# Kernel optimization log

Measured on AMD Instinct MI355X. Metric: run time of the kernel, lower is better.

The kernel has to match this reference:

```python
"""Hybrid bidirectional encoder trunk: DEPTH post-norm (DeepNorm) layers.

Each layer:
  token-mix sublayer: one combined input projection of the residual stream feeds three
  parallel branches -- (A) short gated depthwise-conv mixer, (B) differential attention with
  a shared T5 relative-position bias, (C) cross-attention into fixed memory tokens. Each branch
  is projected to D_MODEL, the branches are merged by per-channel sigmoid gates computed from
  the input, and one output projection follows. x <- LN(alpha*x + mix(x)).
  channel-mix sublayer: squared-ReLU MLP. x <- LN(alpha*x + mlp(x)).

Inputs: x (BATCH, SEQ, D_MODEL), mem (BATCH, MEM_LEN, D_MODEL), per-layer weights stacked on a
leading DEPTH axis, rel_bias (REL_BUCKETS, DIFF_HEADS) shared by all layers.
Output: (BATCH, SEQ, D_MODEL).
"""
import math
import jax, jax.numpy as jnp
from jax import lax
import numpy as np

D_MODEL = 1024
BATCH = 8
SEQ = 2048
DEPTH = 4

MEM_LEN = 256
CONV_WIDTH = D_MODEL
CONV_K = 3
DIFF_HEADS = 8
DIFF_DK = 64
DIFF_DV = 2 * DIFF_DK
DIFF_Q = DIFF_HEADS * 2 * DIFF_DK
DIFF_V = DIFF_HEADS * DIFF_DV
MEM_HEADS = 4
MEM_DH = 256
MEM_W = MEM_HEADS * MEM_DH
N_BRANCH = 3
D_FF = 4 * D_MODEL
REL_BUCKETS = 32
REL_MAX_DIST = 128
Q_BLOCK = 128
LN_EPS = 1e-5
DEEPNORM_ALPHA = (2 * DEPTH) ** 0.25
DEEPNORM_BETA = (8 * DEPTH) ** -0.25
IN_GROUPS = [CONV_WIDTH, CONV_WIDTH, CONV_WIDTH, DIFF_Q, DIFF_Q, DIFF_V, MEM_W, N_BRANCH * D_MODEL]
N_IN = sum(IN_GROUPS)
IN_SPLITS = [int(v) for v in np.cumsum(IN_GROUPS)[:-1]]


def layer_norm(x, g, b):
    xf = x.astype(jnp.float32)
    mu = jnp.mean(xf, axis=-1, keepdims=True)
    var = jnp.mean(jnp.square(xf - mu), axis=-1, keepdims=True)
    return ((xf - mu) * lax.rsqrt(var + LN_EPS) * g + b).astype(x.dtype)


def rms_norm(x, g):
    xf = x.astype(jnp.float32)
    return (xf * lax.rsqrt(jnp.mean(xf * xf, axis=-1, keepdims=True) + LN_EPS) * g).astype(x.dtype)


def t5_bucket(rel):
    nb = REL_BUCKETS // 2
    max_exact = nb // 2
    ret = (rel > 0).astype(jnp.int32) * nb
    n = jnp.abs(rel)
    nf = jnp.maximum(n, 1).astype(jnp.float32)
    large = max_exact + (jnp.log(nf / max_exact) / math.log(REL_MAX_DIST / max_exact)
                         * (nb - max_exact)).astype(jnp.int32)
    large = jnp.minimum(large, nb - 1)
    return ret + jnp.where(n < max_exact, n, large)


def diff_attention(q1, q2, k1, k2, v, rel_bias, lam):
    B, S, H, DK = q1.shape
    nblk = S // Q_BLOCK
    scale = DIFF_DK ** -0.5
    qb1 = (q1 * scale).reshape(B, nblk, Q_BLOCK, H, DK).transpose(1, 0, 2, 3, 4)
    qb2 = (q2 * scale).reshape(B, nblk, Q_BLOCK, H, DK).transpose(1, 0, 2, 3, 4)
    kpos = jnp.arange(S, dtype=jnp.int32)

    def one_block(args):
        i, qa, qb = args
        qpos = i * Q_BLOCK + jnp.arange(Q_BLOCK, dtype=jnp.int32)
        bucket = t5_bucket(kpos[None, :] - qpos[:, None])
        bias = jnp.take(rel_bias, bucket, axis=0).transpose(2, 0, 1).astype(jnp.float32)
        s1 = jnp.einsum('bqhd,bkhd->bhqk', qa, k1).astype(jnp.float32) + bias[None]
        s2 = jnp.einsum('bqhd,bkhd->bhqk', qb, k2).astype(jnp.float32) + bias[None]
        p = jax.nn.softmax(s1, axis=-1) - lam * jax.nn.softmax(s2, axis=-1)
        return jnp.einsum('bhqk,bkhd->bqhd', p.astype(v.dtype), v)

    out = lax.map(one_block, (jnp.arange(nblk, dtype=jnp.int32), qb1, qb2))
    return out.transpose(1, 0, 2, 3, 4).reshape(B, S, H, v.shape[-1])


def token_mix(x, mem, w_in, b_gate, conv_w, w_conv_out, lam_p, subln_g, w_diff_out,
              rel_bias, w_mem_kv, w_mem_out, w_o, lam_init):
    B, S, D = x.shape
    proj = x @ w_in
    c_h, c_b, c_c, dq, dk, dv, mq, gl = jnp.split(proj, IN_SPLITS, axis=-1)

    y = lax.conv_general_dilated(c_c * c_h, conv_w[:, None, :].astype(x.dtype), (1,),
                                 [(CONV_K // 2, CONV_K // 2)],
                                 dimension_numbers=('NWC', 'WIO', 'NWC'),
                                 feature_group_count=CONV_WIDTH)
    out_a = (c_b * y) @ w_conv_out

    lf = lam_p.astype(jnp.float32)
    lam = (jnp.exp(jnp.sum(lf[0] * lf[1])) - jnp.exp(jnp.sum(lf[2] * lf[3])) + lam_init)
    q = dq.reshape(B, S, DIFF_HEADS, 2, DIFF_DK)
    k = dk.reshape(B, S, DIFF_HEADS, 2, DIFF_DK)
    v = dv.reshape(B, S, DIFF_HEADS, DIFF_DV)
    att = diff_attention(q[..., 0, :], q[..., 1, :], k[..., 0, :], k[..., 1, :], v, rel_bias, lam)
    att = rms_norm(att, subln_g) * (1.0 - lam_init)
    out_b = att.reshape(B, S, DIFF_V) @ w_diff_out

    mk, mv = jnp.split(mem @ w_mem_kv, 2, axis=-1)
    mk = mk.reshape(B, -1, MEM_HEADS, MEM_DH)
    mv = mv.reshape(B, -1, MEM_HEADS, MEM_DH)
    mqh = mq.reshape(B, S, MEM_HEADS, MEM_DH) * (MEM_DH ** -0.5)
    s = jnp.einsum('bqhd,bkhd->bhqk', mqh, mk).astype(jnp.float32)
    p = jax.nn.softmax(s, axis=-1)
    o = jnp.einsum('bhqk,bkhd->bqhd', p.astype(mv.dtype), mv).reshape(B, S, MEM_W)
    out_c = o @ w_mem_out

    g = jax.nn.sigmoid((gl + b_gate).astype(jnp.float32)).astype(x.dtype)
    ga, gb, gc = jnp.split(g, N_BRANCH, axis=-1)
    merged = ga * out_a + gb * out_b + gc * out_c
    return merged @ w_o


def setup_inputs(seed: int = 0) -> dict:
    key = jax.random.key(seed)
    ks = jax.random.split(key, 20)
    L, D = DEPTH, D_MODEL
    nrm = lambda k, shp: jax.random.normal(k, shp, dtype=jnp.float32)
    return {
        'x': nrm(ks[0], (BATCH, SEQ, D)),
        'mem': nrm(ks[1], (BATCH, MEM_LEN, D)),
        'w_in': nrm(ks[2], (L, D, N_IN)) * D ** -0.5,
        'b_gate': 0.1 * nrm(ks[3], (L, N_BRANCH * D)),
        'conv_w': nrm(ks[4], (L, CONV_K, CONV_WIDTH)) * CONV_K ** -0.5,
        'w_conv_out': nrm(ks[5], (L, CONV_WIDTH, D)) * CONV_WIDTH ** -0.5,
        'diff_lambda': 0.1 * nrm(ks[6], (L, 4, DIFF_DK)),
        'subln_g': 1.0 + 0.1 * nrm(ks[7], (L, DIFF_DV)),
        'w_diff_out': nrm(ks[8], (L, DIFF_V, D)) * DIFF_V ** -0.5,
        'rel_bias': 0.5 * nrm(ks[9], (REL_BUCKETS, DIFF_HEADS)),
        'w_mem_kv': nrm(ks[10], (L, D, 2 * MEM_W)) * D ** -0.5,
        'w_mem_out': nrm(ks[11], (L, MEM_W, D)) * MEM_W ** -0.5,
        'w_o': nrm(ks[12], (L, D, D)) * (D ** -0.5 * DEEPNORM_BETA),
        'ln1_g': 1.0 + 0.1 * nrm(ks[13], (L, D)),
        'ln1_b': 0.1 * nrm(ks[14], (L, D)),
        'w_mlp1': nrm(ks[15], (L, D, D_FF)) * D ** -0.5,
        'w_mlp2': nrm(ks[16], (L, D_FF, D)) * (D_FF ** -0.5 * DEEPNORM_BETA),
        'ln2_g': 1.0 + 0.1 * nrm(ks[17], (L, D)),
        'ln2_b': 0.1 * nrm(ks[18], (L, D)),
    }


def reference(x, mem, w_in, b_gate, conv_w, w_conv_out, diff_lambda, subln_g, w_diff_out,
              rel_bias, w_mem_kv, w_mem_out, w_o, ln1_g, ln1_b, w_mlp1, w_mlp2, ln2_g, ln2_b):
    for l in range(DEPTH):
        lam_init = 0.8 - 0.6 * math.exp(-0.3 * l)
        h = token_mix(x, mem, w_in[l], b_gate[l], conv_w[l], w_conv_out[l], diff_lambda[l],
                      subln_g[l], w_diff_out[l], rel_bias, w_mem_kv[l], w_mem_out[l], w_o[l],
                      lam_init)
        x = layer_norm(DEEPNORM_ALPHA * x + h, ln1_g[l], ln1_b[l])
        f = jnp.square(jax.nn.relu(x @ w_mlp1[l])) @ w_mlp2[l]
        x = layer_norm(DEEPNORM_ALPHA * x + f, ln2_g[l], ln2_b[l])
    return x
```

## Files before the change

### kernel.hip

```cpp
#include <hip/hip_runtime.h>
#include <hip/hip_cooperative_groups.h>
#include <cstdio>
#include <cstdint>
namespace cg = cooperative_groups;
namespace pg8 {
#define PG8_LAS __attribute__((address_space(3)))
typedef unsigned short bf16_t;
typedef short bf16x8 __attribute__((ext_vector_type(8)));
typedef float f32x4 __attribute__((ext_vector_type(4)));
typedef unsigned u32x4 __attribute__((ext_vector_type(4)));
constexpr int BM = 256, BK = 64, HALF = 128, HTB = HALF * BK * 2  , STAGE_BYTES = 8 * HTB, NXCD = 8, WGM = 8;

__host__ __device__ __forceinline__ int lds_byte(int r, int c) { const int st = (r >> 4) * 2 + (c >> 5), rr = r & 15, cc = c & 31, ob = rr * 64 + cc * 2; return st * 1024 + (ob ^ (((ob >> 9) & 1) << 5)); }
__host__ __device__ __forceinline__ void stage_rc(int b, int& R, int& C) { const int st = b / 1024, sb = b % 1024, swz = sb ^ (((sb >> 9) & 1) << 5); R = (st >> 1) * 16 + swz / 64; C = (st & 1) * 32 + (swz % 64) / 2; }
__host__ __device__ __forceinline__ int perm32(int rho) { const int n = rho >> 4, i = rho & 15; return 8 * (i >> 2) + 4 * n + (i & 3); }

struct Unit { int pm, pn; };
struct Gemm { const bf16_t* A; const bf16_t* Bt; int M, N, K; };

struct StaticOrder {
    int nM, nN, nwg, G, c;
    __host__ __device__ void init(int M, int N, int G_, int c_) { nM = M / BM; nN = N / BM; nwg = nM * nN; G = G_; c = c_; }
    __host__ __device__ bool next(int i, Unit& u) const {
        const long L = (long)i * G + c; if (L >= nwg) return false;
// ... 223 lines not shown
#undef PG8_BAR
#undef PG8_SCHED
}
}

constexpr int D_MODEL = 1024, BATCH = 8, SEQ = 2048, DEPTH = 4, MEM_LEN = 256, NIN = 10240, D_FF = 4096;
constexpr int M_TOK = BATCH * SEQ;
constexpr int COL_CH = 0, COL_CB = 1024, COL_CC = 2048, COL_DQ = 3072, COL_DK = 4096, COL_DV = 5120, COL_MQ = 6144, COL_GL = 7168;
constexpr float LN_EPS = 1e-5f, LOG2E = 1.4426950408889634f;
constexpr float DN_ALPHA = 1.681792830507429f;
constexpr int MKV_LD = DEPTH * 2048;

namespace att {
using bf16 = unsigned short;
using bf16x8 = __attribute__((ext_vector_type(8))) short;
using s16x4  = __attribute__((ext_vector_type(4))) short;
using f32x16 = __attribute__((ext_vector_type(16))) float;
using u32x4  = __attribute__((ext_vector_type(4))) unsigned;
constexpr int KVBLK = 64;
constexpr int SHM_T = 16384;
constexpr int LDS_WS = 65536, LDS_TBL = 65536 + 2048, LDS_MISC = 65536 + 2048 + 1280;
#define KSWZ(row, colB) ((row) * 256 + ((colB) ^ (((row) & 7) << 4)))
#define SBAR() __builtin_amdgcn_sched_barrier(0)
constexpr float THR = 8.f;
__device__ __forceinline__ int crow(int r, int hi) { return (r & 3) + 8 * (r >> 2) + 4 * hi; }
__device__ __forceinline__ unsigned cvtpk(float lo, float hi) { unsigned r; asm volatile("v_cvt_pk_bf16_f32 %0, %1, %2" : "=v"(r) : "v"(lo), "v"(hi)); return r; }
__device__ __forceinline__ bf16x8 ld8(const bf16* p) { return *reinterpret_cast<const bf16x8*>(p); }

__device__ __forceinline__ int t5_bucket(int rel) {
  const int n = rel < 0 ? -rel : rel; int v;
  if (n < 8) v = n; else if (n < 12) v = 8; else if (n < 16) v = 9; else if (n < 23) v = 10; else if (n < 32) v = 11; else if (n < 46) v = 12; else if (n < 64) v = 13; else if (n < 91) v = 14; else v = 15;
  return (rel > 0 ? 16 : 0) + v;
}
__device__ __forceinline__ void add_bias(f32x16& p0, f32x16& p1, int key0, int qw0, int r32, int hi, const float* tbl) {
  const int dmin = key0 - qw0 - 31, dmax = key0 + 63 - qw0;
  if (dmin >= 128) { const float c = tbl[256];
#pragma unroll
    for (int r = 0; r < 16; ++r) { p0[r] += c; p1[r] += c; } }
  else if (dmax <= -128) { const float c = tbl[0];
#pragma unroll
    for (int r = 0; r < 16; ++r) { p0[r] += c; p1[r] += c; } }
  else { const int base = key0 - qw0 - r32 + 128 + 4 * hi;
#pragma unroll
    for (int r = 0; r < 16; ++r) { const int d = base + (r & 3) + 8 * (r >> 2); const int i0 = min(max(d, 0), 256), i1 = min(max(d + 32, 0), 256); p0[r] += tbl[i0]; p1[r] += tbl[i1]; } }
}
__device__ __forceinline__ void partialSM(f32x16& p0, f32x16& p1, float& m_reg, float& mn, float& alpha) {
  float pmax = p0[0];
#pragma unroll
  for (int r = 1; r < 16; ++r) pmax = fmaxf(pmax, p0[r]);
#pragma unroll
  for (int r = 0; r < 16; ++r) pmax = fmaxf(pmax, p1[r]);
  { auto rr = __builtin_amdgcn_permlane32_swap(__float_as_uint(pmax), __float_as_uint(pmax), false, false);
    pmax = fmaxf(__uint_as_float(rr[0]), __uint_as_float(rr[1])); }
  if (__builtin_expect(__all(pmax - m_reg <= THR), 1)) { mn = m_reg; alpha = 1.f; }
  else { mn = fmaxf(m_reg, pmax); alpha = __builtin_amdgcn_exp2f(m_reg - mn); m_reg = mn; }
#pragma unroll
  for (int r = 0; r < 16; ++r) { p0[r] -= mn; p1[r] -= mn; }
#pragma unroll
  for (int r = 0; r < 16; ++r) p0[r] = __builtin_amdgcn_exp2f(p0[r]);
}
#define PK4(P, BASE, OUT) do { unsigned a0 = cvtpk(P[BASE + 0], P[BASE + 1]), a1 = cvtpk(P[BASE + 2], P[BASE + 3]);   \
    unsigned b0 = cvtpk(P[BASE + 4], P[BASE + 5]), b1 = cvtpk(P[BASE + 6], P[BASE + 7]);                              \
    auto r0 = __builtin_amdgcn_permlane32_swap(a0, b0, false, false); auto r1 = __builtin_amdgcn_permlane32_swap(a1, b1, false, false); \
    u32x4 w = {r0[0], r1[0], r0[1], r1[1]}; OUT = *reinterpret_cast<bf16x8*>(&w); } while (0)
__device__ __forceinline__ void finishSM(f32x16& p0, f32x16& p1, float alpha, float& l_reg, bf16x8& pa0, bf16x8& pa1, bf16x8& pa2, bf16x8& pa3) {
#pragma unroll
  for (int r = 0; r < 16; ++r) p1[r] = __builtin_amdgcn_exp2f(p1[r]);
  float ps = 0;
#pragma unroll
  for (int r = 0; r < 16; ++r) ps += p0[r];
#pragma unroll
  for (int r = 0; r < 16; ++r) ps += p1[r];
  { auto rr = __builtin_amdgcn_permlane32_swap(__float_as_uint(ps), __float_as_uint(ps), false, false);
    ps = __uint_as_float(rr[0]) + __uint_as_float(rr[1]); }
  l_reg = l_reg * alpha + ps;
  PK4(p0, 0, pa0); PK4(p0, 8, pa1); PK4(p1, 0, pa2); PK4(p1, 8, pa3);
}
template <int NS, bool ZERO> __device__ __forceinline__ void qkt(f32x16& p0, f32x16& p1, const char* Ks, const bf16x8* qr, int cb0, int r32, int hi) {
  if (ZERO) { p0 = f32x16{}; p1 = f32x16{}; }
#pragma unroll
  for (int d0 = 0; d0 < NS; ++d0) { const int cb = cb0 + (d0 * 16 + hi * 8) * 2;
    bf16x8 b0 = *reinterpret_cast<const bf16x8*>(Ks + KSWZ(r32, cb));
    bf16x8 b1 = *reinterpret_cast<const bf16x8*>(Ks + KSWZ(32 + r32, cb));
    p0 = __builtin_amdgcn_mfma_f32_32x32x16_bf16(b0, qr[d0], p0, 0, 0, 0);
    p1 = __builtin_amdgcn_mfma_f32_32x32x16_bf16(b1, qr[d0], p1, 0, 0, 0); }
}
__device__ __forceinline__ int v_st(int k, int c) { const int kk = (k & ~0xC) | ((k & 4) << 1) | ((k & 8) >> 1); return ((kk >> 3) * 4 + (c >> 5)) * 512 + ((kk & 7) * 32 + (c & 31)) * 2; }
__device__ __forceinline__ int v_rd_base(int lane) { return ((lane & 3) << 3) | (((lane >> 2) & 3) << 6) | (((lane >> 4) & 1) << 5) | (((lane >> 5) & 1) << 8); }
constexpr int v_rd_off(int d0, int ks, int half) { return d0 * 512 + ks * 4096 + half * 2048; }
template <int OFF> __device__ __forceinline__ s16x4 tr_read(int vb) {
  s16x4 r; asm volatile("ds_read_b64_tr_b16 %0, %1 offset:%2" : "=&v"(r) : "v"(vb), "i"(OFF) : "memory"); return r;
}
template <int D0> __device__ __forceinline__ void pv_one(f32x16& od, int vb, bf16x8 pa0, bf16x8 pa1, bf16x8 pa2, bf16x8 pa3) {
  const s16x4 l0 = tr_read<v_rd_off(D0, 0, 0)>(vb), h0 = tr_read<v_rd_off(D0, 0, 1)>(vb), l1 = tr_read<v_rd_off(D0, 1, 0)>(vb), h1 = tr_read<v_rd_off(D0, 1, 1)>(vb);
  const s16x4 l2 = tr_read<v_rd_off(D0, 2, 0)>(vb), h2 = tr_read<v_rd_off(D0, 2, 1)>(vb), l3 = tr_read<v_rd_off(D0, 3, 0)>(vb), h3 = tr_read<v_rd_off(D0, 3, 1)>(vb);
  asm volatile("s_waitcnt lgkmcnt(0)" ::: "memory"); SBAR();
#define PKV(L, H) (bf16x8){L[0], L[1], L[2], L[3], H[0], H[1], H[2], H[3]}
  od = __builtin_amdgcn_mfma_f32_32x32x16_bf16(pa0, PKV(l0, h0), od, 0, 0, 0);
  od = __builtin_amdgcn_mfma_f32_32x32x16_bf16(pa1, PKV(l1, h1), od, 0, 0, 0);
  od = __builtin_amdgcn_mfma_f32_32x32x16_bf16(pa2, PKV(l2, h2), od, 0, 0, 0);
  od = __builtin_amdgcn_mfma_f32_32x32x16_bf16(pa3, PKV(l3, h3), od, 0, 0, 0);
#undef PKV
}
__device__ __forceinline__ void pv_d0(f32x16* o, int vb, bf16x8 pa0, bf16x8 pa1, bf16x8 pa2, bf16x8 pa3) {
  pv_one<0>(o[0], vb, pa0, pa1, pa2, pa3); pv_one<1>(o[1], vb, pa0, pa1, pa2, pa3); pv_one<2>(o[2], vb, pa0, pa1, pa2, pa3); pv_one<3>(o[3], vb, pa0, pa1, pa2, pa3);
}

__device__ __forceinline__ void diff_unit(const bf16* __restrict__ proj, bf16* __restrict__ att_out, int b, int h, int qb, float lam, float post,
                                          const float* __restrict__ subln_g, const float* __restrict__ rel_bias, char* lds) {
  int tid = threadIdx.x; asm volatile("" : "+v"(tid));
  const int wid = __builtin_amdgcn_readfirstlane(tid >> 6), lane = tid & 63, r32 = lane & 31, hi = lane >> 5, map = wid >> 2, wq = wid & 3;
  char* V_lds = lds; char* K_lds = lds + 2 * SHM_T;
  float* ws = (float*)(lds + LDS_WS) + wid * 64; float* li_l = ws; float* al_l = ws + 32;
  float* tbl = (float*)(lds + LDS_TBL);
  if (tid < 257) tbl[tid] = rel_bias[t5_bucket(tid - 128) * 8 + h] * LOG2E;
  const long tok0 = (long)b * SEQ;
  const bf16* Qw = proj + (tok0 + qb * 128 + wq * 32 + r32) * NIN + COL_DQ + h * 128 + map * 64 + hi * 8;
  const bf16* Kh = proj + tok0 * NIN + COL_DK + h * 128;
  const bf16* Vh = proj + tok0 * NIN + COL_DV + h * 128;
  float m_reg = -1e30f, l_reg = 0; f32x16 o[4] = {}; bf16x8 qr[4];
#pragma unroll
  for (int d0 = 0; d0 < 4; ++d0) qr[d0] = ld8(Qw + d0 * 16);
  const int sr = tid >> 4, sc = (tid & 15) * 8, vst0 = v_st(sr, sc), vst1 = v_st(32 + sr, sc);
  const int vb0 = (int)(uintptr_t)V_lds + v_rd_base(lane);
  const int qw0 = qb * 128 + wq * 32, cbm = map * 128;
  struct { bf16x8 vs0, vs1, ks0, ks1; } sr_[2];
#define SLOAD(i, k0) do { sr_[i].vs0 = ld8(&Vh[(long)((k0) + sr) * NIN + sc]); sr_[i].vs1 = ld8(&Vh[(long)((k0) + 32 + sr) * NIN + sc]); \
    sr_[i].ks0 = ld8(&Kh[(long)((k0) + sr) * NIN + sc]); sr_[i].ks1 = ld8(&Kh[(long)((k0) + 32 + sr) * NIN + sc]); } while (0)
#define SWRITE(bb, i) do { *(bf16x8*)(V_lds + (bb) * SHM_T + vst0) = sr_[i].vs0;          \
    *(bf16x8*)(V_lds + (bb) * SHM_T + vst1) = sr_[i].vs1; const int kc = sc * 2;               \
    *(bf16x8*)(K_lds + (bb) * SHM_T + KSWZ(sr, kc)) = sr_[i].ks0;                       \
    *(bf16x8*)(K_lds + (bb) * SHM_T + KSWZ(32 + sr, kc)) = sr_[i].ks1; } while (0)
#define SWAIT() asm volatile("s_waitcnt vmcnt(4)" ::: "memory")
#define RESC(a) do { if (__any((a) < 1.f)) { if (hi == 0) al_l[r32] = (a); asm volatile("s_waitcnt lgkmcnt(0)" ::: "memory"); \
    _Pragma("unroll") for (int d = 0; d < 4; ++d) _Pragma("unroll") for (int r = 0; r < 16; ++r) o[d][r] *= al_l[crow(r, hi)]; } } while (0)
  f32x16 pA0, pA1, pB0, pB1; float mnA, mnB, alA, alB; bf16x8 pa0, pa1, pa2, pa3; constexpr int NT = SEQ / KVBLK;
  SLOAD(0, 0); asm volatile("s_waitcnt vmcnt(0)" ::: "memory"); SWRITE(0, 0); __syncthreads();
  qkt<4, true>(pA0, pA1, K_lds, qr, cbm, r32, hi); add_bias(pA0, pA1, 0, qw0, r32, hi, tbl); partialSM(pA0, pA1, m_reg, mnA, alA);
  SLOAD(1, KVBLK); SLOAD(0, 2 * KVBLK);
  SWAIT(); SWRITE(1, 1); __syncthreads();
  for (int j = 1; j + 1 < NT; j += 2) {
    SBAR(); qkt<4, true>(pB0, pB1, K_lds + SHM_T, qr, cbm, r32, hi);
    finishSM(pA0, pA1, alA, l_reg, pa0, pa1, pa2, pa3); SBAR();
    SLOAD(1, (j + 2) * KVBLK); SBAR();
    pv_d0(o, vb0, pa0, pa1, pa2, pa3); add_bias(pB0, pB1, j * KVBLK, qw0, r32, hi, tbl); partialSM(pB0, pB1, m_reg, mnB, alB);
    __syncthreads(); SWAIT(); SWRITE(0, 0);
    RESC(alB); __syncthreads();
    SBAR(); qkt<4, true>(pA0, pA1, K_lds, qr, cbm, r32, hi);
    finishSM(pB0, pB1, alB, l_reg, pa0, pa1, pa2, pa3); SBAR();
    if (j + 3 < NT) SLOAD(0, (j + 3) * KVBLK); SBAR();
    pv_d0(o, vb0 + SHM_T, pa0, pa1, pa2, pa3); add_bias(pA0, pA1, (j + 1) * KVBLK, qw0, r32, hi, tbl); partialSM(pA0, pA1, m_reg, mnA, alA);
    __syncthreads(); SWAIT(); SWRITE(1, 1);
    RESC(alA); __syncthreads();
  }
  SBAR(); qkt<4, true>(pB0, pB1, K_lds + SHM_T, qr, cbm, r32, hi);
  finishSM(pA0, pA1, alA, l_reg, pa0, pa1, pa2, pa3); SBAR();
  pv_d0(o, vb0, pa0, pa1, pa2, pa3); add_bias(pB0, pB1, (NT - 1) * KVBLK, qw0, r32, hi, tbl); partialSM(pB0, pB1, m_reg, mnB, alB);
  __syncthreads(); RESC(alB);
  finishSM(pB0, pB1, alB, l_reg, pa0, pa1, pa2, pa3); SBAR();
  pv_d0(o, vb0 + SHM_T, pa0, pa1, pa2, pa3);
  if (hi == 0) li_l[r32] = l_reg; asm volatile("s_waitcnt lgkmcnt(0)" ::: "memory");
  float rli[16];
#pragma unroll
  for (int r = 0; r < 16; ++r) rli[r] = __builtin_amdgcn_rcpf(li_l[crow(r, hi)]);
#pragma unroll
  for (int d0 = 0; d0 < 4; ++d0)
#pragma unroll
    for (int r = 0; r < 16; ++r) o[d0][r] *= rli[r];
  __syncthreads();
  float* X = (float*)lds;
  if (map == 1) {
#pragma unroll
    for (int d0 = 0; d0 < 4; ++d0)
#pragma unroll
      for (int r = 0; r < 16; ++r) X[((wq * 4 + d0) * 16 + r) * 64 + lane] = o[d0][r];
  }
  __syncthreads();
  if (map == 0) {
    float rs[16];
#pragma unroll
    for (int r = 0; r < 16; ++r) { float ss = 0.f;
#pragma unroll
      for (int d0 = 0; d0 < 4; ++d0) { o[d0][r] -= lam * X[((wq * 4 + d0) * 16 + r) * 64 + lane]; ss += o[d0][r] * o[d0][r]; }
      ss += __shfl_xor(ss, 1); ss += __shfl_xor(ss, 2); ss += __shfl_xor(ss, 4); ss += __shfl_xor(ss, 8); ss += __shfl_xor(ss, 16);
      rs[r] = post / sqrtf(ss * (1.f / 128.f) + LN_EPS); }
    bf16* Ow = att_out + (tok0 + qb * 128 + wq * 32) * D_MODEL + h * 128 + r32;
#pragma unroll
    for (int d0 = 0; d0 < 4; ++d0) { const float g = subln_g[d0 * 32 + r32];
#pragma unroll
      for (int r = 0; r < 16; ++r) Ow[(long)crow(r, hi) * D_MODEL + d0 * 32] = (bf16)(cvtpk(o[d0][r] * rs[r] * g, 0.f) & 0xffffu); }
  }
  __syncthreads();
#undef SLOAD
#undef SWRITE
#undef SWAIT
#undef RESC
}

__device__ __forceinline__ void mem_unit(const bf16* __restrict__ proj, const bf16* __restrict__ mkv, bf16* __restrict__ memo, int b, int h, int qb, char* lds) {
  int tid = threadIdx.x; asm volatile("" : "+v"(tid));
  const int wid = __builtin_amdgcn_readfirstlane(tid >> 6), lane = tid & 63, r32 = lane & 31, hi = lane >> 5;
  float* ws = (float*)(lds + LDS_WS) + wid * 64; float* li_l = ws;
  const long tok0 = (long)b * SEQ;
  const bf16* Qw = proj + (tok0 + qb * 256 + wid * 32 + r32) * NIN + COL_MQ + h * 256 + hi * 8;
  const bf16* Kb = mkv + (long)(b * MEM_LEN) * MKV_LD + h * 256;
  const bf16* Vb = Kb + 1024;
  const int sr = tid >> 4, sc = (tid & 15) * 8, vst0 = v_st(sr, sc), vst1 = v_st(32 + sr, sc), kst0 = KSWZ(sr, sc * 2), kst1 = KSWZ(32 + sr, sc * 2);
  const int vb0 = (int)(uintptr_t)lds + v_rd_base(lane);
  f32x16 s[4][2]; bf16x8 qr[8]; bf16x8 g0, g1;
#define MLOAD(st) do { const bf16* src_ = ((st) < 8 ? Kb : Vb) + (long)(((st) & 3) * 64 + sr) * MKV_LD + (((st) >> 2) & 1) * 128 + sc; g0 = ld8(src_); g1 = ld8(src_ + 32L * MKV_LD); } while (0)
#define MWRITE(st) do { char* dst_ = lds + ((st) & 1) * SHM_T; if ((st) < 8) { *(bf16x8*)(dst_ + kst0) = g0; *(bf16x8*)(dst_ + kst1) = g1; } else { *(bf16x8*)(dst_ + vst0) = g0; *(bf16x8*)(dst_ + vst1) = g1; } } while (0)
  MLOAD(0); MWRITE(0); __syncthreads();
#pragma unroll
  for (int st = 0; st < 8; ++st) {
    MLOAD(st + 1);
    if ((st & 3) == 0) {
#pragma unroll
      for (int d0 = 0; d0 < 8; ++d0) qr[d0] = ld8(Qw + (st >> 2) * 128 + d0 * 16); }
    if (st < 4) qkt<8, true>(s[st & 3][0], s[st & 3][1], lds + (st & 1) * SHM_T, qr, 0, r32, hi);
    else        qkt<8, false>(s[st & 3][0], s[st & 3][1], lds + (st & 1) * SHM_T, qr, 0, r32, hi);
    MWRITE(st + 1); __syncthreads();
  }
  float mx = s[0][0][0];
#pragma unroll
  for (int kt = 0; kt < 4; ++kt)
#pragma unroll
    for (int j = 0; j < 2; ++j)
#pragma unroll
      for (int r = 0; r < 16; ++r) mx = fmaxf(mx, s[kt][j][r]);
  { auto rr = __builtin_amdgcn_permlane32_swap(__float_as_uint(mx), __float_as_uint(mx), false, false); mx = fmaxf(__uint_as_float(rr[0]), __uint_as_float(rr[1])); }
  float ps = 0.f;
#pragma unroll
  for (int kt = 0; kt < 4; ++kt)
#pragma unroll
    for (int j = 0; j < 2; ++j)
#pragma unroll
      for (int r = 0; r < 16; ++r) { const float e = __builtin_amdgcn_exp2f(s[kt][j][r] - mx); s[kt][j][r] = e; ps += e; }
  { auto rr = __builtin_amdgcn_permlane32_swap(__float_as_uint(ps), __float_as_uint(ps), false, false); ps = __uint_as_float(rr[0]) + __uint_as_float(rr[1]); }
  if (hi == 0) li_l[r32] = ps; asm volatile("s_waitcnt lgkmcnt(0)" ::: "memory");
  float rli[16];
#pragma unroll
  for (int r = 0; r < 16; ++r) rli[r] = __builtin_amdgcn_rcpf(li_l[crow(r, hi)]);
  bf16x8 pa[4][4];
#pragma unroll
  for (int kt = 0; kt < 4; ++kt) { PK4(s[kt][0], 0, pa[kt][0]); PK4(s[kt][0], 8, pa[kt][1]); PK4(s[kt][1], 0, pa[kt][2]); PK4(s[kt][1], 8, pa[kt][3]); }
  bf16* Ow = memo + (tok0 + qb * 256 + wid * 32) * D_MODEL + h * 256 + r32;
  f32x16 o[4] = {};
#pragma unroll
  for (int st = 8; st < 16; ++st) {
    if (st + 1 < 16) MLOAD(st + 1);
    pv_d0(o, vb0 + (st & 1) * SHM_T, pa[st & 3][0], pa[st & 3][1], pa[st & 3][2], pa[st & 3][3]);
    if ((st & 3) == 3) {
#pragma unroll
      for (int d0 = 0; d0 < 4; ++d0)
#pragma unroll
        for (int r = 0; r < 16; ++r) { Ow[(long)crow(r, hi) * D_MODEL + ((st >> 2) & 1) * 128 + d0 * 32] = (bf16)(cvtpk(o[d0][r] * rli[r], 0.f) & 0xffffu); o[d0][r] = 0.f; } }
    if (st + 1 < 16) MWRITE(st + 1);
    __syncthreads();
  }
#undef MLOAD
#undef MWRITE
}
#undef PK4
#undef SBAR
}

#define LAS __attribute__((address_space(3)))
typedef unsigned short bf16;
typedef unsigned v4u __attribute__((ext_vector_type(4)));
typedef float f32x4 __attribute__((ext_vector_type(4)));
constexpr int NWAVES = 8, LDS_BYTES = 147456;
constexpr size_t MiB = 1u << 20;
constexpr size_t WS_WIN = 1 * MiB;
constexpr size_t WS_WOTH = 21 * MiB;
constexpr size_t WOTH_STRIDE = 24 * MiB, WO_OFF = 6 * MiB, W1_OFF = 8 * MiB, W2_OFF = 16 * MiB;
constexpr size_t WS_WMKV = 69 * MiB;
constexpr size_t WS_MEMB = 85 * MiB;
constexpr size_t WS_MKV = 89 * MiB;
constexpr size_t WS_XB = 121 * MiB;
constexpr size_t WS_A3 = 153 * MiB;
constexpr size_t WS_MERGED = 249 * MiB;
constexpr size_t WS_PROJ = 281 * MiB;
constexpr size_t WS_END = 601 * MiB;

__device__ __forceinline__ unsigned f2bf(float f) { unsigned u = __builtin_bit_cast(unsigned, f); return (u + 0x7fffu + ((u >> 16) & 1u)) >> 16; }
__device__ __forceinline__ unsigned pk2(float lo, float hi) { return f2bf(lo) | (f2bf(hi) << 16); }
__device__ __forceinline__ float wave_sum(float v) {
#pragma unroll
    for (int o = 1; o < 64; o <<= 1) v += __shfl_xor(v, o);
    return v;
}
__device__ __forceinline__ void transpose_item(const float* __restrict__ W, int K, int N, bf16* __restrict__ WT, LAS float* scr, int item, int lane) {
    const int nblk = N / 32, kb = item / nblk, nb = item % nblk, k0 = 64 * kb, n0 = 32 * nb;
#pragma unroll 8
    for (int i = 0; i < 32; ++i) { const int kk = 2 * i + (lane >> 5); scr[kk * 33 + (lane & 31)] = W[(size_t)(k0 + kk) * N + n0 + (lane & 31)]; }
    asm volatile("s_waitcnt lgkmcnt(0)" ::: "memory");
    const int c = lane & 7;
#pragma unroll
    for (int j = 0; j < 4; ++j) { const int n = (lane >> 3) + 8 * j; const LAS float* s = scr + (8 * c) * 33 + n;
        v4u o; o.x = pk2(s[0 * 33], s[1 * 33]); o.y = pk2(s[2 * 33], s[3 * 33]); o.z = pk2(s[4 * 33], s[5 * 33]); o.w = pk2(s[6 * 33], s[7 * 33]);
        *(v4u*)(WT + (size_t)(n0 + n) * K + k0 + 8 * c) = o; }
    asm volatile("s_waitcnt lgkmcnt(0)" ::: "memory");
}
struct Args { const float* in[19]; float* out; unsigned char* ws; };
enum { I_X = 0, I_MEM, I_WIN, I_BGATE, I_CONVW, I_WCONVOUT, I_LAMBDA, I_SUBLN, I_WDIFFOUT, I_RELBIAS, I_WMEMKV, I_WMEMOUT, I_WO, I_LN1G, I_LN1B, I_WMLP1, I_WMLP2, I_LN2G, I_LN2B };

__device__ __forceinline__ void convert_layer_weights(const Args& a, int l, LAS float* scr, int gw, int NGW, int lane) {
    unsigned char* ws = a.ws;
    bf16* win_t = (bf16*)(ws + WS_WIN); bf16* oth = (bf16*)(ws + WS_WOTH + (size_t)(l & 1) * WOTH_STRIDE);
    constexpr int I_IN = 16 * 320, I_SQ = 16 * 32, I_1 = 16 * 128, I_2 = 64 * 32, NITEMS = I_IN + 4 * I_SQ + I_1 + I_2;
    for (int it = gw; it < NITEMS; it += NGW) {
        int r = it;
        if (r < I_IN) { transpose_item(a.in[I_WIN] + (size_t)l * 1024 * NIN, 1024, NIN, win_t, scr, r, lane); continue; } r -= I_IN;
        if (r < I_SQ) { transpose_item(a.in[I_WCONVOUT] + (size_t)l * 1048576, 1024, 1024, oth, scr, r, lane); continue; } r -= I_SQ;
        if (r < I_SQ) { transpose_item(a.in[I_WDIFFOUT] + (size_t)l * 1048576, 1024, 1024, oth + 1048576, scr, r, lane); continue; } r -= I_SQ;
        if (r < I_SQ) { transpose_item(a.in[I_WMEMOUT] + (size_t)l * 1048576, 1024, 1024, oth + 2 * 1048576, scr, r, lane); continue; } r -= I_SQ;
        if (r < I_SQ) { transpose_item(a.in[I_WO] + (size_t)l * 1048576, 1024, 1024, (bf16*)((unsigned char*)oth + WO_OFF), scr, r, lane); continue; } r -= I_SQ;
        if (r < I_1) { transpose_item(a.in[I_WMLP1] + (size_t)l * 4194304, 1024, 4096, (bf16*)((unsigned char*)oth + W1_OFF), scr, r, lane); continue; } r -= I_1;
        transpose_item(a.in[I_WMLP2] + (size_t)l * 4194304, 4096, 1024, (bf16*)((unsigned char*)oth + W2_OFF), scr, r, lane);
    }
}
__device__ __forceinline__ void cvt_rows(const float* __restrict__ src, bf16* __restrict__ dst, size_t n8, size_t gt, size_t ngt) {
    for (size_t i = gt; i < n8; i += ngt) { const f32x4 a = *(const f32x4*)(src + i * 8), b = *(const f32x4*)(src + i * 8 + 4);
        v4u o; o.x = pk2(a.x, a.y); o.y = pk2(a.z, a.w); o.z = pk2(b.x, b.y); o.w = pk2(b.z, b.w); *(v4u*)(dst + i * 8) = o; }
}
__device__ __forceinline__ void ln_row(const float* vrow, float* orow, bf16* brow, const float* __restrict__ g, const float* __restrict__ bt, int lane) {
    const f32x4* xr = (const f32x4*)vrow + lane;
    f32x4 v[4]; float s = 0.f;
#pragma unroll
    for (int j = 0; j < 4; ++j) { v[j] = xr[64 * j]; s += (v[j].x + v[j].y) + (v[j].z + v[j].w); }
    const float mean = wave_sum(s) * (1.f / 1024.f); float s2 = 0.f;
#pragma unroll
    for (int j = 0; j < 4; ++j) { v[j] = v[j] - mean; s2 += (v[j].x * v[j].x + v[j].y * v[j].y) + (v[j].z * v[j].z + v[j].w * v[j].w); }
    const float rstd = 1.f / sqrtf(wave_sum(s2) * (1.f / 1024.f) + LN_EPS);
    unsigned long long* o8 = (unsigned long long*)brow + lane; f32x4* of = (f32x4*)orow + lane;
#pragma unroll
    for (int j = 0; j < 4; ++j) { const f32x4 gg = *((const f32x4*)g + lane + 64 * j), bb = *((const f32x4*)bt + lane + 64 * j);
        const f32x4 y = v[j] * rstd * gg + bb; of[64 * j] = y;
        o8[64 * j] = (unsigned long long)pk2(y.x, y.y) | ((unsigned long long)pk2(y.z, y.w) << 32); }
}
__device__ __forceinline__ void bf8_to_f32(const v4u& w, float (&f)[8]) {
    f[0] = __uint_as_float(w.x << 16); f[1] = __uint_as_float(w.x & 0xffff0000u); f[2] = __uint_as_float(w.y << 16); f[3] = __uint_as_float(w.y & 0xffff0000u);
    f[4] = __uint_as_float(w.z << 16); f[5] = __uint_as_float(w.z & 0xffff0000u); f[6] = __uint_as_float(w.w << 16); f[7] = __uint_as_float(w.w & 0xffff0000u); }
__device__ __forceinline__ void conv_phase(const bf16* __restrict__ proj, const float* __restrict__ cw, bf16* __restrict__ ain, size_t gt, size_t ngt) {
    for (size_t idx = gt; idx < (size_t)M_TOK * 128; idx += ngt) {
        const int t = (int)(idx >> 7), c8 = (int)(idx & 127) * 8, s = t & (SEQ - 1);
        const bf16* row = proj + (size_t)t * NIN;
        float y[8], hb[8], cb[8];
#pragma unroll
        for (int e = 0; e < 8; ++e) y[e] = 0.f;
#pragma unroll
        for (int j = 0; j < 3; ++j) {
            const int sj = s + j - 1;
            if (sj >= 0 && sj < SEQ) {
                const bf16* rj = row + (long)(j - 1) * NIN;
                bf8_to_f32(*(const v4u*)(rj + COL_CH + c8), hb); bf8_to_f32(*(const v4u*)(rj + COL_CC + c8), cb);
                const f32x4 w0 = *(const f32x4*)(cw + j * 1024 + c8), w1 = *(const f32x4*)(cw + j * 1024 + c8 + 4);
#pragma unroll
                for (int e = 0; e < 4; ++e) { y[e] += w0[e] * (hb[e] * cb[e]); y[4 + e] += w1[e] * (hb[4 + e] * cb[4 + e]); }
            }
        }
        bf8_to_f32(*(const v4u*)(row + COL_CB + c8), cb);
        v4u o; o.x = pk2(cb[0] * y[0], cb[1] * y[1]); o.y = pk2(cb[2] * y[2], cb[3] * y[3]); o.z = pk2(cb[4] * y[4], cb[5] * y[5]); o.w = pk2(cb[6] * y[6], cb[7] * y[7]);
        *(v4u*)(ain + (size_t)t * D_MODEL + c8) = o;
    }
}

__global__ void __launch_bounds__(NWAVES * 64, 2) fwd_megakernel(Args a) {
    extern __shared__ __attribute__((aligned(16))) unsigned char lds[];
    cg::grid_group grid = cg::this_grid();
    const int G = gridDim.x, bx = blockIdx.x, vcu = (G % 8 == 0) ? (bx % 8) * (G / 8) + bx / 8 : bx;
    const int NGW = G * NWAVES; const size_t ngt = (size_t)G * NWAVES * 64;
#define FRESH_TID() int tid = threadIdx.x; asm volatile("" : "+v"(tid)); const int lane = tid & 63, wave = __builtin_amdgcn_readfirstlane(tid >> 6); const int gw = vcu * NWAVES + wave; const size_t gt = (size_t)bx * (NWAVES * 64) + tid; LAS float* scr = (LAS float*)(ldsl + wave * 16384); (void)lane; (void)gw; (void)gt; (void)scr
    unsigned char* ws = a.ws;
    LAS unsigned char* ldsl = (LAS unsigned char*)lds;
    bf16* win_t = (bf16*)(ws + WS_WIN); bf16* wmkv_t = (bf16*)(ws + WS_WMKV); bf16* memb = (bf16*)(ws + WS_MEMB); bf16* mkv = (bf16*)(ws + WS_MKV);
    bf16* xb = (bf16*)(ws + WS_XB); bf16* a3 = (bf16*)(ws + WS_A3); bf16* merged = (bf16*)(ws + WS_MERGED); bf16* proj = (bf16*)(ws + WS_PROJ); bf16* hbuf = proj;
    float* out = a.out;

    { FRESH_TID();
    convert_layer_weights(a, 0, scr, gw, NGW, lane);
    for (int it = gw; it < DEPTH * 16 * 64; it += NGW) { const int l = it / 1024, r = it % 1024;
        transpose_item(a.in[I_WMEMKV] + (size_t)l * 1024 * 2048, 1024, 2048, wmkv_t + (size_t)l * 2048 * 1024, scr, r, lane); }
    cvt_rows(a.in[I_X], xb, (size_t)M_TOK * 1024 / 8, gt, ngt);
    cvt_rows(a.in[I_MEM], memb, (size_t)BATCH * MEM_LEN * 1024 / 8, gt, ngt);
    }
    grid.sync();
    {
        pg8::Gemm g{memb, wmkv_t, BATCH * MEM_LEN, DEPTH * 2048, 1024}; pg8::StaticOrder S; S.init(BATCH * MEM_LEN, DEPTH * 2048, G, bx);
        pg8::EpiBf16<0> E{mkv, MKV_LD};

#ifndef NO_G0
            pg8::gemm_phase<pg8::EpiBf16<0>, pg8::StaticOrder, true, true>(ldsl, g, S, E);
#endif

    }
#pragma unroll 1
    for (int l = 0; l < DEPTH; ++l) {
        bf16* oth = (bf16*)(ws + WS_WOTH + (size_t)(l & 1) * WOTH_STRIDE);
        const float lam_init = 0.8f - 0.6f * expf(-0.3f * (float)l);
        {
            pg8::Gemm g{xb, win_t, M_TOK, NIN, 1024}; pg8::StaticOrder S; S.init(M_TOK, NIN, G, bx);
            pg8::EpiProj E{proj, NIN, a.in[I_BGATE] + (size_t)l * 3072, 0.125f * LOG2E, 0.0625f * LOG2E};

#ifndef NO_GA
            pg8::gemm_phase<pg8::EpiProj, pg8::StaticOrder, true, true>(ldsl, g, S, E);
#endif

        }
        grid.sync();
        {   FRESH_TID();
            conv_phase(proj, a.in[I_CONVW] + (size_t)l * 3072, a3, gt, ngt);
            float* misc = (float*)(lds + att::LDS_MISC);
            if (tid == 0) { const float* lp = a.in[I_LAMBDA] + (size_t)l * 256; float s01 = 0.f, s23 = 0.f;
                for (int i = 0; i < 64; ++i) { s01 += lp[i] * lp[64 + i]; s23 += lp[128 + i] * lp[192 + i]; }
                misc[0] = expf(s01) - expf(s23) + lam_init; }
            __syncthreads();
            const float lam = misc[0];
#ifndef NO_DIFF
            for (int i = 0; i < 4; ++i) { const int id = vcu * 4 + i; if (id >= 1024) break;
                att::diff_unit(proj, a3 + (size_t)M_TOK * 1024, (id >> 4) >> 3, (id >> 4) & 7, id & 15, lam, 1.f - lam_init, a.in[I_SUBLN] + (size_t)l * 128, a.in[I_RELBIAS], (char*)lds); }
#endif
#ifndef NO_MEM
            { const int id = vcu; if (id < 256) att::mem_unit(proj, mkv + (size_t)l * 2048, a3 + (size_t)2 * M_TOK * 1024, (id >> 3) >> 2, (id >> 3) & 3, id & 7, (char*)lds); }
#endif
            __syncthreads();
            if (l + 1 < DEPTH) convert_layer_weights(a, l + 1, scr, gw, NGW, lane);
        }
        grid.sync();
        {
            pg8::Gemm g{a3, oth, 3 * M_TOK, 3 * 1024, 1024}; pg8::MergeOrder S; S.init(M_TOK, 1024, G, bx);
            pg8::EpiMerge E{proj + COL_GL, NIN, merged, 1024};

#ifndef NO_GC
            pg8::gemm_phase<pg8::EpiMerge, pg8::MergeOrder, true, true>(ldsl, g, S, E);
#endif

        }
        grid.sync();
        {
            pg8::Gemm g{merged, (bf16*)((unsigned char*)oth + WO_OFF), M_TOK, 1024, 1024}; pg8::StaticOrder S; S.init(M_TOK, 1024, G, bx);
            pg8::EpiResid E{l == 0 ? a.in[I_X] : out, out, 1024, DN_ALPHA};

#ifndef NO_GD
            pg8::gemm_phase<pg8::EpiResid, pg8::StaticOrder, true, true>(ldsl, g, S, E);
#endif

        }
        grid.sync();
        { FRESH_TID(); for (int m = gw; m < M_TOK; m += NGW) ln_row(out + (size_t)m * 1024, out + (size_t)m * 1024, xb + (size_t)m * 1024, a.in[I_LN1G] + (size_t)l * 1024, a.in[I_LN1B] + (size_t)l * 1024, lane); }
        grid.sync();
        {
            pg8::Gemm g{xb, (bf16*)((unsigned char*)oth + W1_OFF), M_TOK, D_FF, 1024}; pg8::StaticOrder S; S.init(M_TOK, D_FF, G, bx);
            pg8::EpiBf16<1> E{hbuf, D_FF};

#ifndef NO_GE
            pg8::gemm_phase<pg8::EpiBf16<1>, pg8::StaticOrder, true, true>(ldsl, g, S, E);
#endif

        }
        grid.sync();
        {
            pg8::Gemm g{hbuf, (bf16*)((unsigned char*)oth + W2_OFF), M_TOK, 1024, D_FF}; pg8::StaticOrder S; S.init(M_TOK, 1024, G, bx);
            pg8::EpiResid E{out, out, 1024, DN_ALPHA};

#ifndef NO_GD
            pg8::gemm_phase<pg8::EpiResid, pg8::StaticOrder, true, true>(ldsl, g, S, E);
#endif

        }
        grid.sync();
        { FRESH_TID(); for (int m = gw; m < M_TOK; m += NGW) ln_row(out + (size_t)m * 1024, out + (size_t)m * 1024, xb + (size_t)m * 1024, a.in[I_LN2G] + (size_t)l * 1024, a.in[I_LN2B] + (size_t)l * 1024, lane); }
        grid.sync();
    }
}

extern "C" void kernel_launch(void* const* d_in, const int* in_sizes, int n_in, void* d_out, int out_size, void* d_ws, size_t ws_size, hipStream_t stream) {
    static int grid = 0;
    if (grid == 0) {
        if (n_in != 19 || in_sizes[0] != M_TOK * 1024 || out_size != M_TOK * 1024 || ws_size < WS_END) {
            fprintf(stderr, "kernel_launch: unexpected shapes: n_in %d in0 %d out %d ws %zu (need >= %zu)\n", n_in, n_in > 0 ? in_sizes[0] : -1, out_size, ws_size, (size_t)WS_END); grid = -1; return; }
        int dev = 0, cus = 0, per_cu = 0;
        hipGetDevice(&dev); hipDeviceGetAttribute(&cus, hipDeviceAttributeMultiprocessorCount, dev);
        if (hipFuncSetAttribute((const void*)fwd_megakernel, hipFuncAttributeMaxDynamicSharedMemorySize, LDS_BYTES) != hipSuccess) { fprintf(stderr, "kernel_launch: hipFuncSetAttribute failed\n"); grid = -1; return; }
        if (hipOccupancyMaxActiveBlocksPerMultiprocessor(&per_cu, (const void*)fwd_megakernel, NWAVES * 64, LDS_BYTES) != hipSuccess || per_cu < 1) { fprintf(stderr, "kernel_launch: occupancy query says %d blocks per CU\n", per_cu); per_cu = 1; }
        (void)hipGetLastError();
        grid = cus;
        if (grid != 256) fprintf(stderr, "kernel_launch: %d CUs: this kernel is laid out for 256\n", grid);
    }
    if (grid < 0) return;
    Args a{};
    for (int i = 0; i < 19; ++i) a.in[i] = (const float*)d_in[i];
    a.out = (float*)d_out; a.ws = (unsigned char*)d_ws;
    void* args[] = {&a};
    hipError_t e = hipLaunchCooperativeKernel((const void*)fwd_megakernel, dim3(grid), dim3(NWAVES * 64), args, LDS_BYTES, stream);
    if (e != hipSuccess) fprintf(stderr, "kernel_launch: cooperative launch failed: %s (grid %d)\n", hipGetErrorString(e), grid);
}
```

Measured before the change: 6.192 ms.

## Replace cooperative grid.sync with hierarchical per-XCD atomic barrier

Swaps most grid-wide cooperative syncs in the layer loop for a custom two-level barrier. Blocks first count arrivals within their XCD, then one leader per XCD arrives at a top-level counter and releases its local group. The aim is to cut the cross-die atomic traffic and latency of the generic grid barrier. It adds a workspace memset per launch, spin-with-timeout logic, and memory-ordering risk if the fences are insufficient. It also assumes the first 64KB of workspace is otherwise unused.

```diff
diff --git a/kernel.hip b/kernel.hip
--- a/kernel.hip
+++ b/kernel.hip
@@ -549,6 +549,74 @@
         *(v4u*)(WT + (size_t)(n0 + n) * K + k0 + 8 * c) = o; }
     asm volatile("s_waitcnt lgkmcnt(0)" ::: "memory");
 }
+#define XB_TMO      128
+#define XB_XCNT(j)  (256  + 64 * (j))
+#define XB_XSUB(j)  (1280 + 64 * (j))
+#define XB_XGEN(j)  (2304 + 64 * (j))
+#define XB_TOP      3328
+#define XB_TOPGEN   3392
+#define XCD_BAR_WORDS 3456
+#define XB_SPIN_CAP (1u << 18)
+
+__device__ __forceinline__ unsigned xb_ld(unsigned* p)              { return __hip_atomic_load(p, __ATOMIC_RELAXED, __HIP_MEMORY_SCOPE_AGENT); }
+__device__ __forceinline__ unsigned xb_add(unsigned* p, unsigned v) { return __hip_atomic_fetch_add(p, v, __ATOMIC_RELAXED, __HIP_MEMORY_SCOPE_AGENT); }
+__device__ __forceinline__ unsigned xb_xcc_id() { return (unsigned)__builtin_amdgcn_s_getreg((3 << 11) | 20) & 0xFu; }
+#define XB_SPIN(cond, bar) do { unsigned _sp = 0; while (cond) { __builtin_amdgcn_s_sleep(1); \
+    if ((++_sp & 255u) == 0u) { if (xb_ld(&(bar)[XB_TMO])) break; if (_sp > XB_SPIN_CAP) { atomicAdd(&(bar)[XB_TMO], 1u); break; } } } } while (0)
+
+struct XcdBarrier {
+    unsigned* bar; unsigned x;
+    volatile LAS unsigned* st;
+};
+
+__device__ __forceinline__ XcdBarrier xcd_barrier_post(unsigned* bar, volatile LAS unsigned* st) {
+    XcdBarrier b; b.bar = bar; b.x = xb_xcc_id(); b.st = st;
+    if (threadIdx.x == 0) (void)xb_add(&bar[XB_XCNT(b.x)], 1u);
+    return b;
+}
+__device__ __forceinline__ void xcd_barrier_complete(unsigned* bar, unsigned x, unsigned& nloc, unsigned& nx) {
+    const unsigned G = gridDim.x * gridDim.y * gridDim.z;
+    unsigned sum, cnt, mine, sp = 0u;
+    for (;;) {
+        sum = 0u; cnt = 0u; mine = 0u;
+#pragma unroll
+        for (unsigned j = 0; j < 16; ++j) { const unsigned c = xb_ld(&bar[XB_XCNT(j)]); sum += c; cnt += (c > 0u) ? 1u : 0u; mine = (j == x) ? c : mine; }
+        if (sum == G) break;
+        __builtin_amdgcn_s_sleep(1);
+        if ((++sp & 255u) == 0u) { if (xb_ld(&bar[XB_TMO])) break; if (sp > XB_SPIN_CAP) { atomicAdd(&bar[XB_TMO], 1u); break; } }
+    }
+    nloc = mine > 0u ? mine : 1u; nx = cnt > 0u ? cnt : 1u;
+}
+
+__device__ __forceinline__ void xcd_barrier(const XcdBarrier& b) {
+    asm volatile("s_waitcnt vmcnt(0)" ::: "memory");
+    __syncthreads();
+    if (threadIdx.x == 0) {
+        unsigned* bar = b.bar;
+        __builtin_amdgcn_s_waitcnt(0);
+        unsigned nloc = b.st[0], nx = b.st[1];
+        if (nloc == 0u) { xcd_barrier_complete(bar, b.x, nloc, nx); b.st[0] = nloc; b.st[1] = nx; }
+        const unsigned old = xb_add(&bar[XB_XSUB(b.x)], 1u);
+        const unsigned gen = old / nloc;
+        if (old + 1u == (gen + 1u) * nloc) {
+            __builtin_amdgcn_fence(__ATOMIC_RELEASE, "agent");
+            asm volatile("s_waitcnt vmcnt(0)" ::: "memory");
+            const unsigned og = xb_add(&bar[XB_TOP], 1u);
+            const unsigned tg = og / nx;
+            if (og + 1u == (tg + 1u) * nx) xb_add(&bar[XB_TOPGEN], 1u);
+            else XB_SPIN(xb_ld(&bar[XB_TOPGEN]) == tg, bar);
+            __builtin_amdgcn_fence(__ATOMIC_ACQUIRE, "agent");
+            xb_add(&bar[XB_XGEN(b.x)], 1u);
+            asm volatile("s_waitcnt vmcnt(0)" ::: "memory");
+        } else {
+            XB_SPIN(xb_ld(&bar[XB_XGEN(b.x)]) == gen, bar);
+            __builtin_amdgcn_fence(__ATOMIC_ACQUIRE, "agent");
+            asm volatile("s_waitcnt vmcnt(0)" ::: "memory");
+        }
+    }
+    __syncthreads();
+}
+
 struct Args { const float* in[19]; float* out; unsigned char* ws; };
 enum { I_X = 0, I_MEM, I_WIN, I_BGATE, I_CONVW, I_WCONVOUT, I_LAMBDA, I_SUBLN, I_WDIFFOUT, I_RELBIAS, I_WMEMKV, I_WMEMOUT, I_WO, I_LN1G, I_LN1B, I_WMLP1, I_WMLP2, I_LN2G, I_LN2B };
 
@@ -624,6 +692,10 @@
     bf16* win_t = (bf16*)(ws + WS_WIN); bf16* wmkv_t = (bf16*)(ws + WS_WMKV); bf16* memb = (bf16*)(ws + WS_MEMB); bf16* mkv = (bf16*)(ws + WS_MKV);
     bf16* xb = (bf16*)(ws + WS_XB); bf16* a3 = (bf16*)(ws + WS_A3); bf16* merged = (bf16*)(ws + WS_MERGED); bf16* proj = (bf16*)(ws + WS_PROJ); bf16* hbuf = proj;
     float* out = a.out;
+    volatile LAS unsigned* MISC = (volatile LAS unsigned*)(ldsl + 131072);
+    if (threadIdx.x < 64) MISC[threadIdx.x] = 0u;
+    __syncthreads();
+    XcdBarrier bar = xcd_barrier_post((unsigned*)ws + 4096, MISC + 8);
 
     { FRESH_TID();
     convert_layer_weights(a, 0, scr, gw, NGW, lane);
@@ -655,7 +727,7 @@
 #endif
 
         }
-        grid.sync();
+        xcd_barrier(bar);
         {   FRESH_TID();
             conv_phase(proj, a.in[I_CONVW] + (size_t)l * 3072, a3, gt, ngt);
             float* misc = (float*)(lds + att::LDS_MISC);
@@ -674,7 +746,7 @@
             __syncthreads();
             if (l + 1 < DEPTH) convert_layer_weights(a, l + 1, scr, gw, NGW, lane);
         }
-        grid.sync();
+        xcd_barrier(bar);
         {
             pg8::Gemm g{a3, oth, 3 * M_TOK, 3 * 1024, 1024}; pg8::MergeOrder S; S.init(M_TOK, 1024, G, bx);
             pg8::EpiMerge E{proj + COL_GL, NIN, merged, 1024};
@@ -684,7 +756,7 @@
 #endif
 
         }
-        grid.sync();
+        xcd_barrier(bar);
         {
             pg8::Gemm g{merged, (bf16*)((unsigned char*)oth + WO_OFF), M_TOK, 1024, 1024}; pg8::StaticOrder S; S.init(M_TOK, 1024, G, bx);
             pg8::EpiResid E{l == 0 ? a.in[I_X] : out, out, 1024, DN_ALPHA};
@@ -694,9 +766,9 @@
 #endif
 
         }
-        grid.sync();
+        xcd_barrier(bar);
         { FRESH_TID(); for (int m = gw; m < M_TOK; m += NGW) ln_row(out + (size_t)m * 1024, out + (size_t)m * 1024, xb + (size_t)m * 1024, a.in[I_LN1G] + (size_t)l * 1024, a.in[I_LN1B] + (size_t)l * 1024, lane); }
-        grid.sync();
+        xcd_barrier(bar);
         {
             pg8::Gemm g{xb, (bf16*)((unsigned char*)oth + W1_OFF), M_TOK, D_FF, 1024}; pg8::StaticOrder S; S.init(M_TOK, D_FF, G, bx);
             pg8::EpiBf16<1> E{hbuf, D_FF};
@@ -706,7 +778,7 @@
 #endif
 
         }
-        grid.sync();
+        xcd_barrier(bar);
         {
             pg8::Gemm g{hbuf, (bf16*)((unsigned char*)oth + W2_OFF), M_TOK, 1024, D_FF}; pg8::StaticOrder S; S.init(M_TOK, 1024, G, bx);
             pg8::EpiResid E{out, out, 1024, DN_ALPHA};
@@ -716,9 +788,9 @@
 #endif
 
         }
-        grid.sync();
+        xcd_barrier(bar);
         { FRESH_TID(); for (int m = gw; m < M_TOK; m += NGW) ln_row(out + (size_t)m * 1024, out + (size_t)m * 1024, xb + (size_t)m * 1024, a.in[I_LN2G] + (size_t)l * 1024, a.in[I_LN2B] + (size_t)l * 1024, lane); }
-        grid.sync();
+        xcd_barrier(bar);
     }
 }
 
@@ -736,6 +808,7 @@
         if (grid != 256) fprintf(stderr, "kernel_launch: %d CUs: this kernel is laid out for 256\n", grid);
     }
     if (grid < 0) return;
+    if (hipMemsetAsync(d_ws, 0, 65536, stream) != hipSuccess) { fprintf(stderr, "kernel_launch: memset failed\n"); return; }
     Args a{};
     for (int i = 0; i < 19; ++i) a.in[i] = (const float*)d_in[i];
     a.out = (float*)d_out; a.ws = (unsigned char*)d_ws;
```

Result: faster. 5.488 ms (-11.4%).
